# Kernel tuning notes

Measured on AMD Instinct MI355X. Metric: run time of the kernel, lower is better.

## Reference

```python
"""One inference step of a hybrid diffusion / flow-matching backbone (DEPTH layers).

Every layer: sandwich RMSNorm + adaLN modulation around (1) a parallel-head-group
token-mixing sub-layer and (2) a dense SwiGLU channel mixer. The mixing width
(= D_MODEL) is split into four equal head groups, all reading one combined input
projection of the same normalised, modulated input:
  A chunked spatial-gating MLP (4 groups x 64 ch, 128x128 position mixing per group)
  B short gated convolution (256 ch, centred depthwise width-3 conv)
  C Fourier mixing (4 channel groups x 64 ch, Re 2-D DFT over positions x channels)
  D multi-head latent attention (4 heads, low-rank KV, decoupled 2-D axial rotary key)
Their outputs are concatenated and passed through one output projection.
Context tokens share the weights, are modulated by c_ctx, and read only context;
latent tokens read all latent tokens plus all context tokens (MLA only; the other
mixers treat context and latent as separate sequences).

Inputs:
  x_prompt    (BATCH, SEQ, D_MODEL)                  context tokens of new requests
  x_sample    (DEC_BATCH, DEC_SEQ, D_MODEL)          noisy latent tokens (grid width GRID_W)
  cache_ckv   (DEC_BATCH, DEPTH, PAST_LEN, KV_LORA)  cached normalised MLA KV latents of the context
  cache_krope (DEC_BATCH, DEPTH, PAST_LEN, QK_ROPE)  cached MLA decoupled keys of the context (no position)
  c           (DEC_BATCH, D_MODEL)                   conditioning vectors of the denoising requests
  c_ctx       (D_MODEL,)                             learned context modulation vector
  weights stacked over DEPTH (see setup_inputs).
Output tuple:
  (y_prompt    (BATCH, SEQ, D_MODEL),
   y_sample    (DEC_BATCH, DEC_SEQ, D_MODEL),
   state_ckv   (BATCH, DEPTH, SEQ, KV_LORA),
   state_krope (BATCH, DEPTH, SEQ, QK_ROPE))
"""
import jax, jax.numpy as jnp
from jax import lax

D_MODEL = 1024
BATCH = 32
SEQ = 256
DEPTH = 4
DEC_BATCH = 4
DEC_SEQ = 4096
PAST_LEN = 256

GRID_W = 64
MIX_WIDTH = D_MODEL
GROUP_W = MIX_WIDTH // 4
A_GROUPS = 4
A_CH = GROUP_W // A_GROUPS
CHUNK = 128
B_WIDTH = GROUP_W
CONV_WIDTH = 3
C_GROUPS = 4
C_CH = GROUP_W // C_GROUPS
MLA_HEADS = 4
QK_NOPE = 64
QK_ROPE = 32
V_DIM = 64
Q_LORA = 192
KV_LORA = 128
ROPE_BASE = 10000.0
AXIS_ROPE = QK_ROPE // 2
Q_BLOCK = 128
FF_HIDDEN = ((8 * D_MODEL // 3 + 255) // 256) * 256
EPS = 1e-6
P_A = 2 * GROUP_W
P_B = 3 * B_WIDTH
P_C = GROUP_W
P_D = Q_LORA + KV_LORA + QK_ROPE
P_TOTAL = P_A + P_B + P_C + P_D
SPLITS = [GROUP_W, 2 * GROUP_W, 2 * GROUP_W + B_WIDTH, 2 * GROUP_W + 2 * B_WIDTH,
          2 * GROUP_W + 3 * B_WIDTH, 2 * GROUP_W + 3 * B_WIDTH + P_C]


def rmsnorm(x, g):
    xf = x.astype(jnp.float32)
    y = xf * lax.rsqrt(jnp.mean(xf * xf, axis=-1, keepdims=True) + EPS)
    return (y * g.astype(jnp.float32)).astype(x.dtype)


def modulation(cond, w_ada, b_ada):
    m = jax.nn.silu(cond) @ w_ada + b_ada
    if cond.ndim == 2:
        m = m[:, None, :]
    return jnp.split(m, 6, axis=-1)


def rope_2d_tables(n):
    rows = n // GRID_W
    row = jnp.repeat(jnp.arange(rows, dtype=jnp.float32), GRID_W)
    col = jnp.tile(jnp.arange(GRID_W, dtype=jnp.float32), rows)
    inv = ROPE_BASE ** (-jnp.arange(0, AXIS_ROPE, 2, dtype=jnp.float32) / AXIS_ROPE)
    ang = jnp.stack([row[:, None] * inv, col[:, None] * inv], axis=1)
    return jnp.cos(ang), jnp.sin(ang)


def apply_rope_2d(x, cos, sin):
    xf = x.astype(jnp.float32)
    xr = xf.reshape(*x.shape[:-1], 2, 2, AXIS_ROPE // 2)
    x1, x2 = xr[..., 0, :], xr[..., 1, :]
    extra = x.ndim - 3
    c = cos.reshape(cos.shape[0], *([1] * extra), 2, AXIS_ROPE // 2)
    s = sin.reshape(sin.shape[0], *([1] * extra), 2, AXIS_ROPE // 2)
    out = jnp.stack([x1 * c - x2 * s, x2 * c + x1 * s], axis=-2)
    return out.reshape(x.shape).astype(x.dtype)


def chunk_mlp(u, v, spat_w, spat_b):
    b, n, _ = v.shape
    vr = v.reshape(b, n // CHUNK, CHUNK, A_GROUPS, A_CH)
    mixed = jnp.einsum('gpq,bnqgc->bnpgc', spat_w, vr) + spat_b.T[None, None, :, :, None]
    return u * mixed.reshape(b, n, GROUP_W)


def short_conv(h, gate_b, gate_c, conv_w, conv_b):
    z = gate_c * h
    zp = jnp.pad(z, ((0, 0), (1, 1), (0, 0)))
    y = zp[:, :-2] * conv_w[0] + zp[:, 1:-1] * conv_w[1] + zp[:, 2:] * conv_w[2] + conv_b
    return gate_b * y


def fourier_mix(x):
    b, n, _ = x.shape
    xg = x.astype(jnp.float32).reshape(b, n, C_GROUPS, C_CH)
    y = jnp.fft.fft2(xg, axes=(1, 3), norm='ortho').real
    return y.reshape(b, n, GROUP_W).astype(x.dtype)


def mla_project(pd, g_q_lora, w_uq, g_kv_lora):
    b, n, _ = pd.shape
    cq, ckv, k_rope = jnp.split(pd, [Q_LORA, Q_LORA + KV_LORA], axis=-1)
    q = (rmsnorm(cq, g_q_lora) @ w_uq).reshape(b, n, MLA_HEADS, QK_NOPE + QK_ROPE)
    q_nope, q_rope = q[..., :QK_NOPE], q[..., QK_NOPE:]
    return q_nope, q_rope, rmsnorm(ckv, g_kv_lora), k_rope


def mla_expand(ckv, w_ukv):
    b, n, _ = ckv.shape
    kv = (ckv @ w_ukv).reshape(b, n, MLA_HEADS, QK_NOPE + V_DIM)
    return kv[..., :QK_NOPE], kv[..., QK_NOPE:]


def mla_attend(q_nope, q_rope, k_nope, k_rope, v):
    b, n = q_nope.shape[:2]
    nb = n // Q_BLOCK
    qn_b = q_nope.reshape(b, nb, Q_BLOCK, MLA_HEADS, QK_NOPE).swapaxes(0, 1)
    qr_b = q_rope.reshape(b, nb, Q_BLOCK, MLA_HEADS, QK_ROPE).swapaxes(0, 1)
    scale = (QK_NOPE + QK_ROPE) ** -0.5

    def block(args):
        qn_i, qr_i = args
        s = (jnp.einsum('bqhd,bkhd->bhqk', qn_i, k_nope, preferred_element_type=jnp.float32)
             + jnp.einsum('bqhr,bkr->bhqk', qr_i, k_rope, preferred_element_type=jnp.float32))
        p = jax.nn.softmax(s * scale, axis=-1).astype(v.dtype)
        return jnp.einsum('bhqk,bkhd->bqhd', p, v)

    o = lax.map(block, (qn_b, qr_b))
    return o.swapaxes(0, 1).reshape(b, n, MLA_HEADS * V_DIM)


def swiglu(h, w_gate_up, w_down):
    g, u = jnp.split(h @ w_gate_up, 2, axis=-1)
    return (jax.nn.silu(g) * u) @ w_down


def trunk_layer(x, cond, ctx_ckv, ctx_krope, w_ada, b_ada, g_pre_mix, g_post_mix,
                g_pre_ffn, g_post_ffn, w_in, spat_w, spat_b, conv_w, conv_b,
                g_q_lora, w_uq, g_kv_lora, w_ukv, w_out, w_gate_up, w_down):
    shift1, scale1, gate1, shift2, scale2, gate2 = modulation(cond, w_ada, b_ada)
    h = rmsnorm(x, g_pre_mix) * (1.0 + scale1) + shift1
    pa_u, pa_v, pb_h, pb_b, pb_c, pc, pd = jnp.split(h @ w_in, SPLITS, axis=-1)
    y_a = chunk_mlp(pa_u, pa_v, spat_w, spat_b)
    y_b = short_conv(pb_h, pb_b, pb_c, conv_w, conv_b)
    y_c = fourier_mix(pc)
    q_nope, q_rope, ckv, k_rope = mla_project(pd, g_q_lora, w_uq, g_kv_lora)
    if ctx_ckv is None:
        k_nope, v = mla_expand(ckv, w_ukv)
        y_d = mla_attend(q_nope, q_rope, k_nope, k_rope, v)
    else:
        cos, sin = rope_2d_tables(x.shape[1])
        q_rope = apply_rope_2d(q_rope, cos, sin)
        k_rope = apply_rope_2d(k_rope, cos, sin)
        k_nope, v = mla_expand(jnp.concatenate([ckv, ctx_ckv], axis=1), w_ukv)
        k_rope_all = jnp.concatenate([k_rope, ctx_krope], axis=1)
        y_d = mla_attend(q_nope, q_rope, k_nope, k_rope_all, v)
    mix = jnp.concatenate([y_a, y_b, y_c, y_d], axis=-1) @ w_out
    x = x + gate1 * rmsnorm(mix, g_post_mix)
    h2 = rmsnorm(x, g_pre_ffn) * (1.0 + scale2) + shift2
    x = x + gate2 * rmsnorm(swiglu(h2, w_gate_up, w_down), g_post_ffn)
    return x, ckv, k_rope


def setup_inputs(seed: int = 0) -> dict:
    key = jax.random.key(seed)
    ks = jax.random.split(key, 24)

    def nrm(k, shape, s):
        return jax.random.normal(k, shape, jnp.float32) * s

    return {
        'x_prompt': nrm(ks[0], (BATCH, SEQ, D_MODEL), 1.0),
        'x_sample': nrm(ks[1], (DEC_BATCH, DEC_SEQ, D_MODEL), 1.0),
        'cache_ckv': nrm(ks[2], (DEC_BATCH, DEPTH, PAST_LEN, KV_LORA), 1.0),
        'cache_krope': nrm(ks[3], (DEC_BATCH, DEPTH, PAST_LEN, QK_ROPE), 1.0),
        'c': nrm(ks[4], (DEC_BATCH, D_MODEL), 1.0),
        'c_ctx': nrm(ks[5], (D_MODEL,), 1.0),
        'w_ada': nrm(ks[6], (DEPTH, D_MODEL, 6 * D_MODEL), 0.5 * D_MODEL ** -0.5),
        'b_ada': nrm(ks[7], (DEPTH, 6 * D_MODEL), 0.01),
        'g_pre_mix': 1.0 + nrm(ks[8], (DEPTH, D_MODEL), 0.01),
        'g_post_mix': 1.0 + nrm(ks[9], (DEPTH, D_MODEL), 0.01),
        'g_pre_ffn': 1.0 + nrm(ks[10], (DEPTH, D_MODEL), 0.01),
        'g_post_ffn': 1.0 + nrm(ks[11], (DEPTH, D_MODEL), 0.01),
        'w_in': nrm(ks[12], (DEPTH, D_MODEL, P_TOTAL), D_MODEL ** -0.5),
        'spat_w': nrm(ks[13], (DEPTH, A_GROUPS, CHUNK, CHUNK), CHUNK ** -0.5),
        'spat_b': 1.0 + nrm(ks[14], (DEPTH, A_GROUPS, CHUNK), 0.01),
        'conv_w': nrm(ks[15], (DEPTH, CONV_WIDTH, B_WIDTH), CONV_WIDTH ** -0.5),
        'conv_b': nrm(ks[16], (DEPTH, B_WIDTH), 0.01),
        'g_q_lora': 1.0 + nrm(ks[17], (DEPTH, Q_LORA), 0.01),
        'w_uq': nrm(ks[18], (DEPTH, Q_LORA, MLA_HEADS * (QK_NOPE + QK_ROPE)), Q_LORA ** -0.5),
        'g_kv_lora': 1.0 + nrm(ks[19], (DEPTH, KV_LORA), 0.01),
        'w_ukv': nrm(ks[20], (DEPTH, KV_LORA, MLA_HEADS * (QK_NOPE + V_DIM)), KV_LORA ** -0.5),
        'w_out': nrm(ks[21], (DEPTH, MIX_WIDTH, D_MODEL), MIX_WIDTH ** -0.5),
        'w_gate_up': nrm(ks[22], (DEPTH, D_MODEL, 2 * FF_HIDDEN), D_MODEL ** -0.5),
        'w_down': nrm(ks[23], (DEPTH, FF_HIDDEN, D_MODEL), FF_HIDDEN ** -0.5),
    }


def reference(x_prompt, x_sample, cache_ckv, cache_krope, c, c_ctx, w_ada, b_ada,
              g_pre_mix, g_post_mix, g_pre_ffn, g_post_ffn, w_in, spat_w, spat_b,
              conv_w, conv_b, g_q_lora, w_uq, g_kv_lora, w_ukv, w_out, w_gate_up, w_down):
    y_prompt = x_prompt
    y_sample = x_sample
    ckv_list = []
    krope_list = []
    for l in range(DEPTH):
        lp = (w_ada[l], b_ada[l], g_pre_mix[l], g_post_mix[l], g_pre_ffn[l], g_post_ffn[l],
              w_in[l], spat_w[l], spat_b[l], conv_w[l], conv_b[l], g_q_lora[l], w_uq[l],
              g_kv_lora[l], w_ukv[l], w_out[l], w_gate_up[l], w_down[l])
        y_prompt, ckv_l, krope_l = trunk_layer(y_prompt, c_ctx, None, None, *lp)
        ckv_list.append(ckv_l)
        krope_list.append(krope_l)
        y_sample, _, _ = trunk_layer(y_sample, c, cache_ckv[:, l], cache_krope[:, l], *lp)
    state_ckv = jnp.stack(ckv_list, axis=1)
    state_krope = jnp.stack(krope_list, axis=1)
    return (y_prompt, y_sample, state_ckv, state_krope)
```

## Files before the change

kernel.hip:

```cpp
#include <hip/hip_runtime.h>
#include <hip/hip_cooperative_groups.h>
#include <cstdio>
#include <cstdint>
namespace cg = cooperative_groups;
namespace pg8 {
#define PG8_LAS __attribute__((address_space(3)))
typedef unsigned short bf16_t;
typedef short bf16x8 __attribute__((ext_vector_type(8)));
typedef float f32x4 __attribute__((ext_vector_type(4)));
typedef unsigned u32x4 __attribute__((ext_vector_type(4)));
constexpr int BM = 256, BK = 64, HALF = 128, HTB = HALF * BK * 2  , STAGE_BYTES = 8 * HTB, NXCD = 8, WGM = 8;

__host__ __device__ __forceinline__ int lds_byte(int r, int c) { const int st = (r >> 4) * 2 + (c >> 5), rr = r & 15, cc = c & 31, ob = rr * 64 + cc * 2; return st * 1024 + (ob ^ (((ob >> 9) & 1) << 5)); }
__host__ __device__ __forceinline__ void stage_rc(int b, int& R, int& C) { const int st = b / 1024, sb = b % 1024, swz = sb ^ (((sb >> 9) & 1) << 5); R = (st >> 1) * 16 + swz / 64; C = (st & 1) * 32 + (swz % 64) / 2; }
__host__ __device__ __forceinline__ int perm32(int rho) { const int n = rho >> 4, i = rho & 15; return 8 * (i >> 2) + 4 * n + (i & 3); }

struct Unit { int pm, pn; };
struct Gemm { const bf16_t* A; const bf16_t* Bt; int M, N, K; };

struct StaticOrder {
    int nM, nN, nwg, G, c;
    __host__ __device__ void init(int M, int N, int G_, int c_) { nM = M / BM; nN = N / BM; nwg = nM * nN; G = G_; c = c_; }
    __host__ __device__ bool next(int i, Unit& u) const {
        const long L = (long)i * G + c; if (L >= nwg) return false;
        int wgid = (int)L; { const int q = nwg / NXCD, r = nwg % NXCD, xcd = wgid % NXCD, off = wgid / NXCD; wgid = (xcd < r ? xcd * (q + 1) : r * (q + 1) + (xcd - r) * q) + off; }
        const int nig = WGM * nN, gid = wgid / nig, fm = gid * WGM, gsz = (nM - fm) < WGM ? (nM - fm) : WGM;
        u.pm = fm + ((wgid % nig) % gsz); u.pn = (wgid % nig) / gsz; return true;
    }
    __device__ __forceinline__ void a_ready(const Unit&) const {}
    __device__ __forceinline__ void done(const Unit&) const {}
};

__device__ __forceinline__ unsigned cvt_pk_bf16(float lo, float hi) { unsigned r; asm volatile("v_cvt_pk_bf16_f32 %0, %1, %2" : "=v"(r) : "v"(lo), "v"(hi)); return r; }
typedef float f32x2 __attribute__((ext_vector_type(2)));
struct EpiStore {
    static constexpr bool PERM = true, AFTER_DRAIN = false;
    bf16_t* O; int ldc; int ncols;
    __device__ __forceinline__ void operator()(const f32x4 (&acc)[2][2][4][2], const Unit& u, int wr, int wc, int fr, int fq) const {
        const int row0 = u.pm * BM + wr * 64 + fr; const int col0 = u.pn * BM + wc * 32 + 8 * fq;
#pragma unroll
        for (int ai = 0; ai < 2; ++ai)
#pragma unroll
            for (int m = 0; m < 4; ++m) { bf16_t* rowp = O + (size_t)(row0 + ai * HALF + m * 16) * ldc + col0;
#pragma unroll
                for (int bj = 0; bj < 2; ++bj) { const f32x4 v0 = acc[ai][bj][m][0], v1 = acc[ai][bj][m][1];
                    u32x4 w; w.x = cvt_pk_bf16(v0[0], v0[1]); w.y = cvt_pk_bf16(v0[2], v0[3]); w.z = cvt_pk_bf16(v1[0], v1[1]); w.w = cvt_pk_bf16(v1[2], v1[3]);
                    if (col0 + bj * HALF < ncols) *(u32x4*)(rowp + bj * HALF) = w; } }
    }
};
struct EpiStoreWT {
    static constexpr bool PERM = true, AFTER_DRAIN = false;
    bf16_t* O; int ldc; int ncols;
    __device__ __forceinline__ void operator()(const f32x4 (&acc)[2][2][4][2], const Unit& u, int wr, int wc, int fr, int fq) const {
        const int row0 = u.pm * BM + wr * 64 + fr; const int col0 = u.pn * BM + wc * 32 + 8 * fq;
#pragma unroll
        for (int ai = 0; ai < 2; ++ai)
#pragma unroll
            for (int m = 0; m < 4; ++m) { bf16_t* rowp = O + (size_t)(row0 + ai * HALF + m * 16) * ldc + col0;
#pragma unroll
                for (int bj = 0; bj < 2; ++bj) { const f32x4 v0 = acc[ai][bj][m][0], v1 = acc[ai][bj][m][1];
                    const unsigned long long lo = (unsigned long long)cvt_pk_bf16(v0[0], v0[1]) | ((unsigned long long)cvt_pk_bf16(v0[2], v0[3]) << 32);
                    const unsigned long long hi = (unsigned long long)cvt_pk_bf16(v1[0], v1[1]) | ((unsigned long long)cvt_pk_bf16(v1[2], v1[3]) << 32);
                    unsigned long long* q = (unsigned long long*)(rowp + bj * HALF);
                    __hip_atomic_store(q, lo, __ATOMIC_RELAXED, __HIP_MEMORY_SCOPE_AGENT); __hip_atomic_store(q + 1, hi, __ATOMIC_RELAXED, __HIP_MEMORY_SCOPE_AGENT); } }
    }
};
__device__ __forceinline__ float silu_mul(float g, float u) { return g * u * __builtin_amdgcn_rcpf(1.f + __expf(-g)); }
struct EpiSwiGLU {
    static constexpr bool PERM = true, AFTER_DRAIN = false;
    bf16_t* O; int ldc;
    __device__ __forceinline__ void operator()(const f32x4 (&acc)[2][2][4][2], const Unit& u, int wr, int wc, int fr, int fq) const {
        const int row0 = u.pm * BM + wr * 64 + fr; const int col0 = u.pn * HALF + wc * 32 + 8 * fq;
#pragma unroll
        for (int ai = 0; ai < 2; ++ai)
#pragma unroll
            for (int m = 0; m < 4; ++m) { bf16_t* rowp = O + (size_t)(row0 + ai * HALF + m * 16) * ldc + col0;
                const f32x4 g0 = acc[ai][0][m][0], g1 = acc[ai][0][m][1], u0 = acc[ai][1][m][0], u1 = acc[ai][1][m][1];
                u32x4 w; w.x = cvt_pk_bf16(silu_mul(g0[0], u0[0]), silu_mul(g0[1], u0[1])); w.y = cvt_pk_bf16(silu_mul(g0[2], u0[2]), silu_mul(g0[3], u0[3]));
                w.z = cvt_pk_bf16(silu_mul(g1[0], u1[0]), silu_mul(g1[1], u1[1])); w.w = cvt_pk_bf16(silu_mul(g1[2], u1[2]), silu_mul(g1[3], u1[3]));
                *(u32x4*)rowp = w; }
    }
};

struct PanelOrder {
    int nN, nwg, G, c; unsigned* cnt;
    __device__ void init(int M, int N, int G_, int c_, unsigned* cnt_) { nN = N / BM; nwg = (M / BM) * nN; G = G_; c = c_; cnt = cnt_; }
    __device__ bool next(int i, Unit& u) const { const long L = (long)i * G + c; if (L >= nwg) return false; u.pm = (int)L / nN; u.pn = (int)L % nN; return true; }
    __device__ __forceinline__ void a_ready(const Unit&) const {}
    __device__ __forceinline__ void done(const Unit& u) const {
        asm volatile("s_waitcnt vmcnt(0)" ::: "memory");
        if ((threadIdx.x & 63) == 0) __hip_atomic_fetch_add(cnt + u.pm, 1u, __ATOMIC_RELAXED, __HIP_MEMORY_SCOPE_AGENT);
    }
};
template <class Epi, class Sched, bool ALIGN_EPI = false, bool SP2 = false>
__device__ __forceinline__ void gemm_phase(PG8_LAS unsigned char* lds, const Gemm g, const Sched& S, const Epi& E) {
    int tid_ = threadIdx.x; asm volatile("" : "+v"(tid_));
    const int tid = tid_, wid = __builtin_amdgcn_readfirstlane(tid >> 6), lane = tid & 63, wr = wid >> 2, wc = wid & 3, fr = lane & 15, fq = lane >> 4;
    const int K = g.K, nt = K / BK;
    unsigned voffA[2], voffB[2];
#pragma unroll
    for (int i = 0; i < 2; ++i) { int R, C; stage_rc(tid * 16 + i * 8192, R, C); const int Rb = Epi::PERM ? ((R & ~31) + perm32(R & 31)) : R;
        voffA[i] = (unsigned)(R * K + C) * 2u; voffB[i] = (unsigned)(Rb * K + C) * 2u; }
    const size_t kstep = (size_t)(BK * 2);
    const size_t hstep = (size_t)HALF * K * 2;
    const size_t tstep = 2 * hstep;
    const unsigned ldsw = (unsigned)wid * 1024u;
    const int aoff = lds_byte(wr * 64 + fr, fq * 8), boff = lds_byte(wc * 32 + fr, fq * 8);
#define PG8_SA(b, h) (((b) * 2 + (h)) * HTB)
#define PG8_SB(b, h) ((4 + (b) * 2 + (h)) * HTB)
#define PG8_STAGE(bufoff, gbase, voff) do { _Pragma("unroll") for (int _i = 0; _i < 2; ++_i) \
        __builtin_amdgcn_global_load_lds((const unsigned*)((const char*)(gbase) + (voff)[_i]), (PG8_LAS unsigned*)(lds + (bufoff) + ldsw + _i * 8192), 16, 0, 0); } while (0)
#define PG8_LDA(dst, b, h) do { _Pragma("unroll") for (int m = 0; m < 4; ++m) _Pragma("unroll") for (int k = 0; k < 2; ++k) dst[m][k] = *(const PG8_LAS bf16x8*)(lds + PG8_SA(b, h) + aoff + m * 2048 + k * 1024); } while (0)
#define PG8_LDB(dst, b, h) do { _Pragma("unroll") for (int n = 0; n < 2; ++n) _Pragma("unroll") for (int k = 0; k < 2; ++k) dst[n][k] = *(const PG8_LAS bf16x8*)(lds + PG8_SB(b, h) + boff + n * 2048 + k * 1024); } while (0)
#define PG8_MMA(ai, bj, At, Bt) do { __builtin_amdgcn_s_setprio(1); _Pragma("unroll") for (int m = 0; m < 4; ++m) _Pragma("unroll") for (int n = 0; n < 2; ++n) _Pragma("unroll") for (int k = 0; k < 2; ++k) \
        acc[ai][bj][m][n] = __builtin_amdgcn_mfma_f32_16x16x32_bf16(Bt[n][k], At[m][k], acc[ai][bj][m][n], 0, 0, 0); __builtin_amdgcn_s_setprio(0); } while (0)
#define PG8_WAIT_V(n) asm volatile("s_waitcnt vmcnt(" #n ")" ::: "memory")
#define PG8_WAIT_L(n) asm volatile("s_waitcnt lgkmcnt(" #n ")" ::: "memory")
#define PG8_BAR __builtin_amdgcn_s_barrier()
#define PG8_SCHED __builtin_amdgcn_sched_barrier(0)
    Unit cur, nxt; int ui = 0;
    if (!S.next(0, cur)) return;
    f32x4 acc[2][2][4][2];
#pragma unroll
    for (int a = 0; a < 2; ++a)
#pragma unroll
        for (int b = 0; b < 2; ++b)
#pragma unroll
            for (int m = 0; m < 4; ++m)
#pragma unroll
                for (int n = 0; n < 2; ++n) acc[a][b][m][n] = (f32x4){0.f, 0.f, 0.f, 0.f};
    bf16x8 At[4][2], B0[2][2], B1[2][2];
    const char* cA = (const char*)g.A + (size_t)cur.pm * tstep; const char* cB = (const char*)g.Bt + (size_t)cur.pn * tstep;
    S.a_ready(cur);
    if constexpr (SP2) {
        PG8_STAGE(PG8_SB(0, 0), cB, voffB); PG8_STAGE(PG8_SB(0, 1), cB + hstep, voffB); PG8_STAGE(PG8_SA(0, 0), cA, voffA); PG8_STAGE(PG8_SA(0, 1), cA + hstep, voffA);
        if (wr == 1) PG8_BAR;
        PG8_WAIT_V(2); PG8_BAR;
        PG8_STAGE(PG8_SB(1, 0), cB + kstep, voffB); PG8_STAGE(PG8_SA(1, 0), cA + kstep, voffA); PG8_STAGE(PG8_SB(1, 1), cB + hstep + kstep, voffB);
        PG8_WAIT_V(6); PG8_BAR;
    } else {
        PG8_STAGE(PG8_SB(0, 0), cB, voffB); PG8_STAGE(PG8_SA(0, 0), cA, voffA); PG8_STAGE(PG8_SB(0, 1), cB + hstep, voffB); PG8_STAGE(PG8_SA(0, 1), cA + hstep, voffA);
        if (wr == 1) PG8_BAR;
        PG8_WAIT_V(4); PG8_BAR;
        PG8_STAGE(PG8_SB(1, 0), cB + kstep, voffB); PG8_STAGE(PG8_SA(1, 0), cA + kstep, voffA); PG8_STAGE(PG8_SB(1, 1), cB + hstep + kstep, voffB);
        PG8_WAIT_V(6); PG8_BAR;
    }
    for (;;) {
        const bool has_next = S.next(ui + 1, nxt);
        const char* nA = has_next ? (const char*)g.A + (size_t)nxt.pm * tstep : cA; const char* nB = has_next ? (const char*)g.Bt + (size_t)nxt.pn * tstep : cB;
        for (int t = 0; t < nt; t += 2) {
            const bool last = (t == nt - 2);
            const char* a1 = cA + (size_t)(t + 1) * kstep;
            const char* a2 = last ? nA : cA + (size_t)(t + 2) * kstep; const char* b2 = last ? nB : cB + (size_t)(t + 2) * kstep;
            const char* a3 = a2 + kstep; const char* b3 = b2 + kstep;
            if (last && has_next) S.a_ready(nxt);
            if constexpr (SP2) {
            PG8_LDB(B0, 0, 0); PG8_LDB(B1, 0, 1); PG8_SCHED; PG8_LDA(At, 0, 0); PG8_STAGE(PG8_SA(1, 1), a1 + hstep, voffA);
            PG8_WAIT_V(8); PG8_WAIT_L(0); PG8_BAR; PG8_MMA(0, 0, At, B0); PG8_MMA(0, 1, At, B1); PG8_BAR; PG8_SCHED;
            PG8_LDA(At, 0, 1); PG8_STAGE(PG8_SB(0, 0), b2, voffB); PG8_STAGE(PG8_SB(0, 1), b2 + hstep, voffB); PG8_STAGE(PG8_SA(0, 0), a2, voffA);
            PG8_WAIT_V(8); PG8_WAIT_L(0); PG8_BAR; PG8_MMA(1, 0, At, B0); PG8_MMA(1, 1, At, B1); PG8_BAR; PG8_SCHED;
            PG8_LDB(B0, 1, 0); PG8_LDB(B1, 1, 1); PG8_SCHED; PG8_LDA(At, 1, 0); PG8_STAGE(PG8_SA(0, 1), a2 + hstep, voffA);
            PG8_WAIT_V(8); PG8_WAIT_L(0); PG8_BAR; PG8_MMA(0, 0, At, B0); PG8_MMA(0, 1, At, B1); PG8_BAR; PG8_SCHED;
            PG8_LDA(At, 1, 1); PG8_STAGE(PG8_SB(1, 0), b3, voffB); PG8_STAGE(PG8_SB(1, 1), b3 + hstep, voffB); PG8_STAGE(PG8_SA(1, 0), a3, voffA);
            PG8_WAIT_V(8); PG8_WAIT_L(0); PG8_BAR; PG8_MMA(1, 0, At, B0); PG8_MMA(1, 1, At, B1); PG8_BAR; PG8_SCHED;
            } else {
            PG8_LDB(B0, 0, 0); PG8_SCHED; PG8_LDA(At, 0, 0); PG8_STAGE(PG8_SA(1, 1), a1 + hstep, voffA);
            PG8_WAIT_L(8); PG8_BAR; PG8_WAIT_L(0); PG8_MMA(0, 0, At, B0); PG8_BAR; PG8_SCHED;
            PG8_LDB(B1, 0, 1); PG8_STAGE(PG8_SB(0, 0), b2, voffB);
            PG8_BAR; PG8_WAIT_L(0); PG8_MMA(0, 1, At, B1); PG8_BAR;
            PG8_LDA(At, 0, 1); PG8_STAGE(PG8_SA(0, 0), a2, voffA);
            PG8_BAR; PG8_WAIT_L(0); PG8_MMA(1, 0, At, B0); PG8_BAR; PG8_SCHED;
            PG8_STAGE(PG8_SB(0, 1), b2 + hstep, voffB);
            PG8_WAIT_V(6); PG8_BAR; PG8_MMA(1, 1, At, B1); PG8_BAR;
            PG8_LDB(B0, 1, 0); PG8_SCHED; PG8_LDA(At, 1, 0); PG8_STAGE(PG8_SA(0, 1), a2 + hstep, voffA);
            PG8_WAIT_L(8); PG8_BAR; PG8_WAIT_L(0); PG8_MMA(0, 0, At, B0); PG8_BAR; PG8_SCHED;
            PG8_LDB(B1, 1, 1); PG8_STAGE(PG8_SB(1, 0), b3, voffB);
            PG8_BAR; PG8_WAIT_L(0); PG8_MMA(0, 1, At, B1); PG8_BAR;
            PG8_LDA(At, 1, 1); PG8_STAGE(PG8_SA(1, 0), a3, voffA);
            PG8_BAR; PG8_WAIT_L(0); PG8_MMA(1, 0, At, B0); PG8_BAR; PG8_SCHED;
            PG8_STAGE(PG8_SB(1, 1), b3 + hstep, voffB);
            PG8_WAIT_V(6); PG8_BAR; PG8_MMA(1, 1, At, B1); PG8_BAR;
            }
        }
        if constexpr (ALIGN_EPI) { if (wr == 0) PG8_BAR; }
        if constexpr (!Epi::AFTER_DRAIN) { E(acc, cur, wr, wc, fr, fq); S.done(cur); }
        if (!has_next) break;
#pragma unroll
        for (int a = 0; a < 2; ++a)
#pragma unroll
            for (int b = 0; b < 2; ++b)
#pragma unroll
                for (int m = 0; m < 4; ++m)
#pragma unroll
                    for (int n = 0; n < 2; ++n) acc[a][b][m][n] = (f32x4){0.f, 0.f, 0.f, 0.f};
        cur = nxt; cA = nA; cB = nB; ++ui;
        if constexpr (ALIGN_EPI) { if (wr == 1) PG8_BAR; }
    }
    PG8_WAIT_V(0);
    if constexpr (!ALIGN_EPI) { if (wr == 0) PG8_BAR; }
    PG8_BAR;
    if constexpr (Epi::AFTER_DRAIN) { E.fused(acc, cur, wr, wc, fr, fq, lds, wid, lane); S.done(cur); }
#undef PG8_SA
#undef PG8_SB
#undef PG8_STAGE
// ... 148 lines not shown
                for (int i = C.tid; i < 1280; i += NTHREADS) { const int j = i >> 8, c2 = i & 255; float sum = p.in[I_BADA][l * 6144 + cb * 256 + c2];
#pragma unroll
                    for (int ww = 0; ww < 8; ++ww) sum += red[ww * 1280 + i];
                    ((float*)(C.ws + WS_MOD))[(size_t)(l * 5 + j) * 6144 + cb * 256 + c2] = sum; }
                __syncthreads();
            }
        }
        __syncthreads();
    }
    {
        const int gt = C.bid * NTHREADS + C.tid, GT = C.G * NTHREADS;
        for (int i = gt; i < 4 * 65536; i += GT) { const int l = i >> 16, e = i & 65535; ((bf16_t*)(C.wl(l) + WL_SP))[e] = (bf16_t)f2bf(p.in[I_SPW][i]); }
        for (int i = gt; i < 4 * 160 * 1024 / 2; i += GT) { const int l = i / (160 * 512), e = i % (160 * 512); ((unsigned*)(C.wl(l) + WL_IN + (size_t)NP * D * 2))[e] = 0u; }
        for (int i = gt; i < 128 * 64; i += GT) { const int m = i >> 6, c = i & 63; const int idx = ((m & 63) * c) & 63; const float a = (float)idx / 32.f;
            ((bf16_t*)(C.ws + WS_F64))[i] = (bf16_t)f2bf(m < 64 ? cospif(a) : sinpif(a)); }
        for (int i = gt; i < 64 * 128; i += GT) { const int k = i >> 7, K = i & 127; const int idx = (k * (K & 63)) & 63; const float a = (float)idx / 32.f; const float cv = cospif(a), sv = sinpif(a);
            ((bf16_t*)(C.ws + WS_T64R))[i] = (bf16_t)f2bf(K < 64 ? cv : -sv);
            ((bf16_t*)(C.ws + WS_T64I))[i] = (bf16_t)f2bf(K < 64 ? -sv : -cv);
            ((bf16_t*)(C.ws + WS_T64B))[i] = (bf16_t)f2bf(K < 64 ? cv : sv); }
        for (int i = gt; i < 256 * 512; i += GT) { const int k = i >> 9, K = i & 511; const int idx = (k * (K & 255)) & 255; const float a = (float)idx / 128.f;
            ((bf16_t*)(C.ws + WS_T256))[i] = (bf16_t)f2bf(K < 256 ? cospif(a) : -sinpif(a)); }
        for (int i = gt; i < 4096; i += GT) { const float a = (float)i / 2048.f; ((f32x2*)(C.ws + WS_TW))[i] = (f32x2){cospif(a), sinpif(a)}; }
        for (int i = gt; i < 512; i += GT) { const int pos = i >> 3, f = i & 7; const float inv = powf(10000.f, -(float)f / 8.f); const float ang = (float)pos * inv;
            ((f32x2*)(C.ws + WS_ROPE))[i] = (f32x2){cosf(ang), sinf(ang)}; }
    }
}

__device__ __forceinline__ void load_row_f32(const float* rowp, int lane, f32x4 (&v)[4]) {
#pragma unroll
    for (int j = 0; j < 4; ++j) v[j] = *(const f32x4*)(rowp + 4 * lane + 256 * j);
}
__device__ __forceinline__ void load_row_bf16(const bf16_t* rowp, int lane, f32x4 (&v)[4]) {
#pragma unroll
    for (int j = 0; j < 4; ++j) { const u32x2 w = *(const u32x2*)(rowp + 4 * lane + 256 * j); v[j] = (f32x4){bflo(w.x), bfhi(w.x), bflo(w.y), bfhi(w.y)}; }
}
__device__ __forceinline__ float row_rstd(const f32x4 (&v)[4]) {
    float s = 0.f;
#pragma unroll
    for (int j = 0; j < 4; ++j) s += (v[j][0] * v[j][0] + v[j][1] * v[j][1]) + (v[j][2] * v[j][2] + v[j][3] * v[j][3]);
    return 1.f / sqrtf(wave_sum(s) * (1.f / 1024.f) + EPS);
}
__device__ __forceinline__ void norm_mod_store(const f32x4 (&x)[4], const float* g, const float* scale, const float* shift, bf16_t* orow, int lane) {
    const float rs = row_rstd(x);
#pragma unroll
    for (int j = 0; j < 4; ++j) { const int c = 4 * lane + 256 * j; const f32x4 gv = *(const f32x4*)(g + c), sv = *(const f32x4*)(scale + c), hv = *(const f32x4*)(shift + c);
        const f32x4 h = x[j] * rs * gv * (1.f + sv) + hv; *(u32x2*)(orow + c) = pk4(h); }
}
__device__ __forceinline__ const float* xin_row(const Ctx& C, int layer, int r) {
    if (layer > 0) return C.p.out + OUT_X + (size_t)r * D;
    size_t za = 0, zb = 0; asm volatile("" : "+s"(za), "+s"(zb));
    const float* a = C.p.in[I_XP] + za; const float* b = C.p.in[I_XS] + zb;
    return r < M_CTX ? a + (size_t)r * D : b + (size_t)(r - M_CTX) * D;
}
__device__ __forceinline__ void phase_norm0(const Ctx& C) {
    const int gw = C.bid * NWAVES + C.wave, NGW = C.G * NWAVES;
    bf16_t* H = (bf16_t*)(C.ws + WS_R1);
    f32x4 xn[4]; load_row_f32(xin_row(C, 0, gw), C.lane, xn);
    for (int r = gw; r < M; r += NGW) { f32x4 x[4];
#pragma unroll
        for (int j = 0; j < 4; ++j) x[j] = xn[j];
        if (r + NGW < M) load_row_f32(xin_row(C, 0, r + NGW), C.lane, xn);
        const int mi = mod_of_row(r);
        norm_mod_store(x, C.p.in[I_GPM], C.mod(0, mi, 1), C.mod(0, mi, 0), H + (size_t)r * D, C.lane); }
}
template <int which  > __device__ __forceinline__ void phase_post(const Ctx& C, int layer) {
    const int gw = C.bid * NWAVES + C.wave, NGW = C.G * NWAVES;
    const bf16_t* T = (const bf16_t*)(C.ws + (which == 0 ? WS_R2 : WS_MLA));
    bf16_t* H = (bf16_t*)(C.ws + WS_R1);
    const float* gpost = (which == 0 ? C.p.in[I_GPOM] : C.p.in[I_GPOF]) + layer * D;
    const bool do_next = (which == 0) || (layer + 1 < DEPTH);
    const int nl = which == 0 ? layer : layer + 1;
    const float* gnext = (which == 0 ? C.p.in[I_GPF] : C.p.in[I_GPM]) + (nl < DEPTH ? nl : 0) * D;
    f32x4 tn[4], xn[4];
    load_row_bf16(T + (size_t)gw * D, C.lane, tn); load_row_f32(which == 0 ? xin_row(C, layer, gw) : C.p.out + OUT_X + (size_t)gw * D, C.lane, xn);
    for (int r = gw; r < M; r += NGW) {
        const int mi = mod_of_row(r);
        f32x4 t[4], x[4];
#pragma unroll
        for (int j = 0; j < 4; ++j) { t[j] = tn[j]; x[j] = xn[j]; }
        if (r + NGW < M) { const int rn = r + NGW; load_row_bf16(T + (size_t)rn * D, C.lane, tn); load_row_f32(which == 0 ? xin_row(C, layer, rn) : C.p.out + OUT_X + (size_t)rn * D, C.lane, xn); }
        const float rs = row_rstd(t); const float* gate = C.mod(layer, mi, which == 0 ? 2 : 5);
        float* xo = C.p.out + OUT_X + (size_t)r * D;
#pragma unroll
        for (int j = 0; j < 4; ++j) { const int c = 4 * C.lane + 256 * j; const f32x4 gv = *(const f32x4*)(gpost + c), ga = *(const f32x4*)(gate + c);
            x[j] = x[j] + ga * (t[j] * rs * gv); *(f32x4*)(xo + c) = x[j]; }
        if (do_next) norm_mod_store(x, gnext, C.mod(nl, mi, which == 0 ? 4 : 1), C.mod(nl, mi, which == 0 ? 3 : 0), H + (size_t)r * D, C.lane);
    }
}

__device__ __forceinline__ void unit_chunk_mlp(const Ctx& C, int layer, int u) {
    const int chunk = u >> 2, g = u & 3, r0 = chunk * 128;
    const bf16_t* PROJ = (const bf16_t*)(C.ws + WS_R2); bf16_t* MIX = (bf16_t*)(C.ws + WS_R1);
    constexpr int VS = 136;
    LAS bf16_t* Vt = (LAS bf16_t*)C.lds;
    { const int q = C.tid >> 2, c0 = (C.tid & 3) * 16; const bf16_t* src = PROJ + (size_t)(r0 + q) * NP + PC_V + g * 64 + c0;
      const bf16x8 v0 = *(const bf16x8*)src, v1 = *(const bf16x8*)(src + 8);
#pragma unroll
      for (int j = 0; j < 8; ++j) { Vt[(c0 + j) * VS + q] = (bf16_t)v0[j]; Vt[(c0 + 8 + j) * VS + q] = (bf16_t)v1[j]; } }
    __syncthreads();
    const int l15 = C.lane & 15, hq = C.lane >> 4, w = C.wave;
    const bf16_t* Wg = (const bf16_t*)(C.wl(layer) + WL_SP) + (size_t)g * 128 * 128;
    bf16x8 bw[4];
#pragma unroll
    for (int ks = 0; ks < 4; ++ks) bw[ks] = *(const bf16x8*)(Wg + (size_t)(w * 16 + l15) * 128 + ks * 32 + 8 * hq);
    const int p = w * 16 + l15; const float bias = C.p.in[I_SPB][(layer * 4 + g) * 128 + p];
#pragma unroll
    for (int ct = 0; ct < 4; ++ct) {
        f32x4 acc = {0.f, 0.f, 0.f, 0.f};
#pragma unroll
        for (int ks = 0; ks < 4; ++ks) { const bf16x8 a = *(const LAS bf16x8*)(Vt + (ct * 16 + l15) * VS + ks * 32 + 8 * hq); acc = mma16(a, bw[ks], acc); }
        const int cc = g * 64 + ct * 16 + 4 * hq; const u32x2 uw = *(const u32x2*)(PROJ + (size_t)(r0 + p) * NP + PC_U + cc);
        f32x4 o; o[0] = bflo(uw.x) * (acc[0] + bias); o[1] = bfhi(uw.x) * (acc[1] + bias); o[2] = bflo(uw.y) * (acc[2] + bias); o[3] = bfhi(uw.y) * (acc[3] + bias);
        *(u32x2*)(MIX + (size_t)(r0 + p) * D + cc) = pk4(o);
    }
    __syncthreads();
}
__device__ __forceinline__ void unit_conv(const Ctx& C, int layer, int u) {
    const bf16_t* PROJ = (const bf16_t*)(C.ws + WS_R2); bf16_t* MIX = (bf16_t*)(C.ws + WS_R1);
    const float* cw = C.p.in[I_CVW] + layer * 3 * 256; const float* cb = C.p.in[I_CVB] + layer * 256;
    for (int it = 0; it < 8; ++it) {
        const int item = it * NTHREADS + C.tid, t = item >> 5, ch = (item & 31) * 8, r = u * 128 + t;
        const int pos = r < M_CTX ? (r & 255) : ((r - M_CTX) & 4095), len = r < M_CTX ? 256 : 4096;
        const bf16_t* base = PROJ + (size_t)r * NP;
        const bf16x8 h1 = *(const bf16x8*)(base + PC_H + ch), c1 = *(const bf16x8*)(base + PC_C + ch), gb = *(const bf16x8*)(base + PC_B + ch);
        bf16x8 h0 = h1, c0 = c1, h2 = h1, c2 = c1; const bool hasp = pos > 0, hasn = pos < len - 1;
        if (hasp) { h0 = *(const bf16x8*)(base - NP + PC_H + ch); c0 = *(const bf16x8*)(base - NP + PC_C + ch); }
        if (hasn) { h2 = *(const bf16x8*)(base + NP + PC_H + ch); c2 = *(const bf16x8*)(base + NP + PC_C + ch); }
        float o[8];
#pragma unroll
        for (int j = 0; j < 8; ++j) {
            const float z0 = hasp ? bf1((bf16_t)h0[j]) * bf1((bf16_t)c0[j]) : 0.f, z1 = bf1((bf16_t)h1[j]) * bf1((bf16_t)c1[j]), z2 = hasn ? bf1((bf16_t)h2[j]) * bf1((bf16_t)c2[j]) : 0.f;
            const float y = z0 * cw[ch + j] + z1 * cw[256 + ch + j] + z2 * cw[512 + ch + j] + cb[ch + j];
            o[j] = bf1((bf16_t)gb[j]) * y; }
// ... 346 lines not shown
            asm volatile("s_waitcnt vmcnt(0)" ::: "memory");
            const unsigned og = xb_add(&bar[XB_TOP], 1u);
            const unsigned tg = og / nx;
            if (og + 1u == (tg + 1u) * nx) xb_add(&bar[XB_TOPGEN], 1u);
            else XB_SPIN(xb_ld(&bar[XB_TOPGEN]) == tg, bar);
            __builtin_amdgcn_fence(__ATOMIC_ACQUIRE, "agent");
            xb_add(&bar[XB_XGEN(b.x)], 1u);
            asm volatile("s_waitcnt vmcnt(0)" ::: "memory");
        } else {
            XB_SPIN(xb_ld(&bar[XB_XGEN(b.x)]) == gen, bar);
            __builtin_amdgcn_fence(__ATOMIC_ACQUIRE, "agent");
            asm volatile("s_waitcnt vmcnt(0)" ::: "memory");
        }
    }
    __syncthreads();
}

__global__ void __launch_bounds__(NTHREADS, 2) mk_fwd(Params p) {
    extern __shared__ __attribute__((aligned(16))) unsigned char lds_raw[];
    cg::grid_group grid = cg::this_grid();
    Ctx C; C.p = p; C.lds = (LAS unsigned char*)lds_raw; C.tid = threadIdx.x; C.lane = C.tid & 63; C.wave = __builtin_amdgcn_readfirstlane(C.tid >> 6); C.bid = blockIdx.x; C.G = gridDim.x; C.ws = p.ws;

    volatile LAS unsigned* bst = (volatile LAS unsigned*)(C.lds + LDS_BYTES - 64);
    if (threadIdx.x < 2) bst[threadIdx.x] = 0u;
    __syncthreads();
    const XcdBarrier bar = xcd_barrier_post((unsigned*)(p.ws + WS_BAR), bst);
    C.refresh(); phase_prologue(C);
    grid.sync();
    C.refresh(); phase_norm0(C);
    xcd_barrier(bar);
#pragma unroll 1
    for (int layer = 0; layer < DEPTH; ++layer) {
        { C.refresh(); bf16_t* R1 = (bf16_t*)(C.ws + WS_R1); bf16_t* R2 = (bf16_t*)(C.ws + WS_R2); unsigned char* wl = C.wl(layer); pg8::Gemm g{R1, (const bf16_t*)(wl + WL_IN), M, NPP, D}; pg8::StaticOrder S; S.init(M, NPP, C.G, C.bid); pg8::EpiStore E{R2, NP, NP};
          pg8::gemm_phase<pg8::EpiStore, pg8::StaticOrder, true, true>(C.lds, g, S, E); }
        xcd_barrier(bar);
        C.refresh();
        for (int u = C.bid; u < 768 + 192 + 128 + 128 + 200; u += C.G) {
            C.refresh();
            if (u < 768) unit_chunk_mlp(C, layer, u);
            else if (u < 960) unit_conv(C, layer, u - 768);
            else if (u < 1088) unit_fourier_ctx(C, u - 960);
            else if (u < 1216) unit_fourier_lat1(C, u - 1088);
            else unit_mla_prep(C, layer, u - 1216);
        }
        xcd_barrier(bar);
        C.refresh();
        for (int u = C.bid; u < 512; u += C.G) {
            C.refresh();
            if (u < 256) unit_attention(C, 128 + u);
            else if (u < 384) unit_attention(C, u - 256);
            else unit_fourier_lat2(C, u - 384);
        }
        xcd_barrier(bar);
        { C.refresh(); bf16_t* R1 = (bf16_t*)(C.ws + WS_R1); bf16_t* R2 = (bf16_t*)(C.ws + WS_R2); unsigned char* wl = C.wl(layer); pg8::Gemm g{R1, (const bf16_t*)(wl + WL_OUT), M, D, D}; pg8::StaticOrder S; S.init(M, D, C.G, C.bid); pg8::EpiStore E{R2, D, D};
          pg8::gemm_phase<pg8::EpiStore, pg8::StaticOrder, true, true>(C.lds, g, S, E); }
        xcd_barrier(bar);
        C.refresh(); phase_post<0>(C, layer);
        xcd_barrier(bar);
        { C.refresh(); bf16_t* R1 = (bf16_t*)(C.ws + WS_R1); bf16_t* R2 = (bf16_t*)(C.ws + WS_R2); unsigned char* wl = C.wl(layer); pg8::Gemm g{R1, (const bf16_t*)(wl + WL_GU), M, 2 * FF, D}; pg8::StaticOrder S; S.init(M, 2 * FF, C.G, C.bid); pg8::EpiSwiGLU E{R2, FF};
          pg8::gemm_phase<pg8::EpiSwiGLU, pg8::StaticOrder, true, true>(C.lds, g, S, E); }
        xcd_barrier(bar);
        { C.refresh(); bf16_t* R2 = (bf16_t*)(C.ws + WS_R2); bf16_t* R3 = (bf16_t*)(C.ws + WS_MLA); unsigned char* wl = C.wl(layer); pg8::Gemm g{R2, (const bf16_t*)(wl + WL_DN), M, D, FF}; pg8::StaticOrder S; S.init(M, D, C.G, C.bid); pg8::EpiStore E{R3, D, D};
          pg8::gemm_phase<pg8::EpiStore, pg8::StaticOrder, true, true>(C.lds, g, S, E);
          if (C.G == 256 && layer + 1 < DEPTH && C.bid >= 128) { C.refresh(); transpose_items(C, (layer + 1) * TI_L + (C.bid - 128), 128, (layer + 2) * TI_L); } }
        xcd_barrier(bar);
        C.refresh(); phase_post<1>(C, layer);
        if (layer + 1 < DEPTH) xcd_barrier(bar);
    }
}

extern "C" void kernel_launch(void* const* d_in, const int* in_sizes, int n_in, void* d_out, int out_size, void* d_ws, size_t ws_size, hipStream_t stream) {
    static int grid = 0;
    if (grid == 0) {
        if (n_in != 24 || ws_size < WS_END) { fprintf(stderr, "kernel_launch: need 24 inputs and %zu bytes of workspace; got %d, %zu\n", (size_t)WS_END, n_in, ws_size); grid = -1; return; }
        int dev = 0, cus = 0, per_cu = 0;
        if (hipGetDevice(&dev) != hipSuccess || hipDeviceGetAttribute(&cus, hipDeviceAttributeMultiprocessorCount, dev) != hipSuccess) { grid = -1; return; }
        if (hipFuncSetAttribute((const void*)mk_fwd, hipFuncAttributeMaxDynamicSharedMemorySize, LDS_BYTES) != hipSuccess) { fprintf(stderr, "kernel_launch: hipFuncSetAttribute failed\n"); grid = -1; return; }
        if (hipOccupancyMaxActiveBlocksPerMultiprocessor(&per_cu, (const void*)mk_fwd, NTHREADS, LDS_BYTES) != hipSuccess || per_cu < 1) fprintf(stderr, "kernel_launch: occupancy query says %d blocks per CU\n", per_cu);
        (void)hipGetLastError();
        grid = cus;
    }
    if (grid < 0) return;
    Params p{};
    for (int i = 0; i < 24; ++i) p.in[i] = (const float*)d_in[i];
    p.out = (float*)d_out; p.ws = (unsigned char*)d_ws;
    if (hipMemsetAsync((char*)d_ws + WS_BAR, 0, WS_BAR_BYTES, stream) != hipSuccess) { fprintf(stderr, "kernel_launch: memset failed\n"); return; }
    void* args[] = {&p};
    hipError_t e = hipLaunchCooperativeKernel((const void*)mk_fwd, dim3(grid), dim3(NTHREADS), args, LDS_BYTES, stream);
    if (e != hipSuccess) fprintf(stderr, "kernel_launch: cooperative launch failed: %s (grid %d)\n", hipGetErrorString(e), grid);
}
```

Before: 3.731 ms.

## Split-K the tail tiles of out and down GEMMs to balance 256-block waves

For the output-projection and FFN down GEMMs (384 tiles over 256 blocks), a new schedule gives every block one full tile and then splits the remaining 128 tiles' K range in half across two blocks. The second half writes to a separate buffer, and the following post-norm phase adds the two partials for rows past the split point. The aim is to remove the half-empty second wave of tiles. The transpose side-work moves from after the down GEMM to after the gate-up GEMM, where it runs on 192 blocks. In exchange the split tiles cost extra bf16 partial writes and reads, and each partial is rounded to bf16 before the sum.

```diff
diff --git a/kernel.hip b/kernel.hip
--- a/kernel.hip
+++ b/kernel.hip
@@ -15,7 +15,7 @@
 __host__ __device__ __forceinline__ void stage_rc(int b, int& R, int& C) { const int st = b / 1024, sb = b % 1024, swz = sb ^ (((sb >> 9) & 1) << 5); R = (st >> 1) * 16 + swz / 64; C = (st & 1) * 32 + (swz % 64) / 2; }
 __host__ __device__ __forceinline__ int perm32(int rho) { const int n = rho >> 4, i = rho & 15; return 8 * (i >> 2) + 4 * n + (i & 3); }
 
-struct Unit { int pm, pn; };
+struct Unit { int pm, pn; int kh, nt, koff; };
 struct Gemm { const bf16_t* A; const bf16_t* Bt; int M, N, K; };
 
 struct StaticOrder {
@@ -25,7 +25,7 @@
         const long L = (long)i * G + c; if (L >= nwg) return false;
         int wgid = (int)L; { const int q = nwg / NXCD, r = nwg % NXCD, xcd = wgid % NXCD, off = wgid / NXCD; wgid = (xcd < r ? xcd * (q + 1) : r * (q + 1) + (xcd - r) * q) + off; }
         const int nig = WGM * nN, gid = wgid / nig, fm = gid * WGM, gsz = (nM - fm) < WGM ? (nM - fm) : WGM;
-        u.pm = fm + ((wgid % nig) % gsz); u.pn = (wgid % nig) / gsz; return true;
+        u.pm = fm + ((wgid % nig) % gsz); u.pn = (wgid % nig) / gsz; u.kh = 0; u.nt = 0; u.koff = 0; return true;
     }
     __device__ __forceinline__ void a_ready(const Unit&) const {}
     __device__ __forceinline__ void done(const Unit&) const {}
@@ -85,11 +85,39 @@
 struct PanelOrder {
     int nN, nwg, G, c; unsigned* cnt;
     __device__ void init(int M, int N, int G_, int c_, unsigned* cnt_) { nN = N / BM; nwg = (M / BM) * nN; G = G_; c = c_; cnt = cnt_; }
-    __device__ bool next(int i, Unit& u) const { const long L = (long)i * G + c; if (L >= nwg) return false; u.pm = (int)L / nN; u.pn = (int)L % nN; return true; }
+    __device__ bool next(int i, Unit& u) const { const long L = (long)i * G + c; if (L >= nwg) return false; u.pm = (int)L / nN; u.pn = (int)L % nN; u.kh = 0; u.nt = 0; u.koff = 0; return true; }
     __device__ __forceinline__ void a_ready(const Unit&) const {}
     __device__ __forceinline__ void done(const Unit& u) const {
         asm volatile("s_waitcnt vmcnt(0)" ::: "memory");
         if ((threadIdx.x & 63) == 0) __hip_atomic_fetch_add(cnt + u.pm, 1u, __ATOMIC_RELAXED, __HIP_MEMORY_SCOPE_AGENT);
+    }
+};
+
+struct SplitTailOrder {
+    int G, c, ntf; bool split;
+    __device__ void init(int K, int G_, int c_) { G = G_; c = c_; ntf = K / BK; split = (G_ == 256); }
+    __device__ bool next(int i, Unit& u) const {
+        if (!split) { const long L = (long)i * G + c; if (L >= 384) return false; u.pm = (int)L >> 2; u.pn = (int)L & 3; u.kh = 0; u.nt = 0; u.koff = 0; return true; }
+        if (i == 0) { const int t = (c & 7) * 32 + (c >> 3); u.pm = t >> 2; u.pn = t & 3; u.kh = 0; u.nt = 0; u.koff = 0; return true; }
+        if (i == 1) { const int t = 256 + (c & 7) * 16 + (c >> 4); u.pm = t >> 2; u.pn = t & 3; u.kh = (c >> 3) & 1; u.nt = ntf / 2; u.koff = u.kh * (ntf / 2) * BK * 2; return true; }
+        return false;
+    }
+    __device__ __forceinline__ void a_ready(const Unit&) const {}
+    __device__ __forceinline__ void done(const Unit&) const {}
+};
+struct EpiStoreSplit {
+    static constexpr bool PERM = true, AFTER_DRAIN = false;
+    bf16_t* O; bf16_t* O1; int ldc;
+    __device__ __forceinline__ void operator()(const f32x4 (&acc)[2][2][4][2], const Unit& u, int wr, int wc, int fr, int fq) const {
+        const int row0 = u.pm * BM + wr * 64 + fr; const int col0 = u.pn * BM + wc * 32 + 8 * fq; bf16_t* base = u.kh ? O1 : O;
+#pragma unroll
+        for (int ai = 0; ai < 2; ++ai)
+#pragma unroll
+            for (int m = 0; m < 4; ++m) { bf16_t* rowp = base + (size_t)(row0 + ai * HALF + m * 16) * ldc + col0;
+#pragma unroll
+                for (int bj = 0; bj < 2; ++bj) { const f32x4 v0 = acc[ai][bj][m][0], v1 = acc[ai][bj][m][1];
+                    u32x4 w; w.x = cvt_pk_bf16(v0[0], v0[1]); w.y = cvt_pk_bf16(v0[2], v0[3]); w.z = cvt_pk_bf16(v1[0], v1[1]); w.w = cvt_pk_bf16(v1[2], v1[3]);
+                    *(u32x4*)(rowp + bj * HALF) = w; } }
     }
 };
 template <class Epi, class Sched, bool ALIGN_EPI = false, bool SP2 = false>
@@ -130,7 +158,7 @@
 #pragma unroll
                 for (int n = 0; n < 2; ++n) acc[a][b][m][n] = (f32x4){0.f, 0.f, 0.f, 0.f};
     bf16x8 At[4][2], B0[2][2], B1[2][2];
-    const char* cA = (const char*)g.A + (size_t)cur.pm * tstep; const char* cB = (const char*)g.Bt + (size_t)cur.pn * tstep;
+    const char* cA = (const char*)g.A + (size_t)cur.pm * tstep + cur.koff; const char* cB = (const char*)g.Bt + (size_t)cur.pn * tstep + cur.koff;
     S.a_ready(cur);
     if constexpr (SP2) {
         PG8_STAGE(PG8_SB(0, 0), cB, voffB); PG8_STAGE(PG8_SB(0, 1), cB + hstep, voffB); PG8_STAGE(PG8_SA(0, 0), cA, voffA); PG8_STAGE(PG8_SA(0, 1), cA + hstep, voffA);
@@ -147,9 +175,10 @@
     }
     for (;;) {
         const bool has_next = S.next(ui + 1, nxt);
-        const char* nA = has_next ? (const char*)g.A + (size_t)nxt.pm * tstep : cA; const char* nB = has_next ? (const char*)g.Bt + (size_t)nxt.pn * tstep : cB;
-        for (int t = 0; t < nt; t += 2) {
-            const bool last = (t == nt - 2);
+        const char* nA = has_next ? (const char*)g.A + (size_t)nxt.pm * tstep + nxt.koff : cA; const char* nB = has_next ? (const char*)g.Bt + (size_t)nxt.pn * tstep + nxt.koff : cB;
+        const int ntc = cur.nt ? cur.nt : nt;
+        for (int t = 0; t < ntc; t += 2) {
+            const bool last = (t == ntc - 2);
             const char* a1 = cA + (size_t)(t + 1) * kstep;
             const char* a2 = last ? nA : cA + (size_t)(t + 2) * kstep; const char* b2 = last ? nB : cB + (size_t)(t + 2) * kstep;
             const char* a3 = a2 + kstep; const char* b3 = b2 + kstep;
@@ -404,6 +433,13 @@
     const float* a = C.p.in[I_XP] + za; const float* b = C.p.in[I_XS] + zb;
     return r < M_CTX ? a + (size_t)r * D : b + (size_t)(r - M_CTX) * D;
 }
+constexpr int SPLIT_ROW0 = 16384;
+__device__ __forceinline__ void load_T(const bf16_t* T, const bf16_t* T1, bool split, int r, int lane, f32x4 (&v)[4]) {
+    load_row_bf16(T + (size_t)r * D, lane, v);
+    if (split && r >= SPLIT_ROW0) { f32x4 w[4]; load_row_bf16(T1 + (size_t)r * D, lane, w);
+#pragma unroll
+        for (int j = 0; j < 4; ++j) v[j] = v[j] + w[j]; }
+}
 __device__ __forceinline__ void phase_norm0(const Ctx& C) {
     const int gw = C.bid * NWAVES + C.wave, NGW = C.G * NWAVES;
     bf16_t* H = (bf16_t*)(C.ws + WS_R1);
@@ -418,19 +454,21 @@
 template <int which  > __device__ __forceinline__ void phase_post(const Ctx& C, int layer) {
     const int gw = C.bid * NWAVES + C.wave, NGW = C.G * NWAVES;
     const bf16_t* T = (const bf16_t*)(C.ws + (which == 0 ? WS_R2 : WS_MLA));
+    const bf16_t* T1 = T + (size_t)M * D - (size_t)SPLIT_ROW0 * D;
+    const bool split = (C.G == 256);
     bf16_t* H = (bf16_t*)(C.ws + WS_R1);
     const float* gpost = (which == 0 ? C.p.in[I_GPOM] : C.p.in[I_GPOF]) + layer * D;
     const bool do_next = (which == 0) || (layer + 1 < DEPTH);
     const int nl = which == 0 ? layer : layer + 1;
     const float* gnext = (which == 0 ? C.p.in[I_GPF] : C.p.in[I_GPM]) + (nl < DEPTH ? nl : 0) * D;
     f32x4 tn[4], xn[4];
-    load_row_bf16(T + (size_t)gw * D, C.lane, tn); load_row_f32(which == 0 ? xin_row(C, layer, gw) : C.p.out + OUT_X + (size_t)gw * D, C.lane, xn);
+    load_T(T, T1, split, gw, C.lane, tn); load_row_f32(which == 0 ? xin_row(C, layer, gw) : C.p.out + OUT_X + (size_t)gw * D, C.lane, xn);
     for (int r = gw; r < M; r += NGW) {
         const int mi = mod_of_row(r);
         f32x4 t[4], x[4];
 #pragma unroll
         for (int j = 0; j < 4; ++j) { t[j] = tn[j]; x[j] = xn[j]; }
-        if (r + NGW < M) { const int rn = r + NGW; load_row_bf16(T + (size_t)rn * D, C.lane, tn); load_row_f32(which == 0 ? xin_row(C, layer, rn) : C.p.out + OUT_X + (size_t)rn * D, C.lane, xn); }
+        if (r + NGW < M) { const int rn = r + NGW; load_T(T, T1, split, rn, C.lane, tn); load_row_f32(which == 0 ? xin_row(C, layer, rn) : C.p.out + OUT_X + (size_t)rn * D, C.lane, xn); }
         const float rs = row_rstd(t); const float* gate = C.mod(layer, mi, which == 0 ? 2 : 5);
         float* xo = C.p.out + OUT_X + (size_t)r * D;
 #pragma unroll
@@ -883,17 +921,17 @@
             else unit_fourier_lat2(C, u - 384);
         }
         xcd_barrier(bar);
-        { C.refresh(); bf16_t* R1 = (bf16_t*)(C.ws + WS_R1); bf16_t* R2 = (bf16_t*)(C.ws + WS_R2); unsigned char* wl = C.wl(layer); pg8::Gemm g{R1, (const bf16_t*)(wl + WL_OUT), M, D, D}; pg8::StaticOrder S; S.init(M, D, C.G, C.bid); pg8::EpiStore E{R2, D, D};
-          pg8::gemm_phase<pg8::EpiStore, pg8::StaticOrder, true, true>(C.lds, g, S, E); }
+        { C.refresh(); bf16_t* R1 = (bf16_t*)(C.ws + WS_R1); bf16_t* R2 = (bf16_t*)(C.ws + WS_R2); unsigned char* wl = C.wl(layer); pg8::Gemm g{R1, (const bf16_t*)(wl + WL_OUT), M, D, D}; pg8::SplitTailOrder S; S.init(D, C.G, C.bid); pg8::EpiStoreSplit E{R2, R2 + (size_t)M * D - (size_t)SPLIT_ROW0 * D, D};
+          pg8::gemm_phase<pg8::EpiStoreSplit, pg8::SplitTailOrder, true, true>(C.lds, g, S, E); }
         xcd_barrier(bar);
         C.refresh(); phase_post<0>(C, layer);
         xcd_barrier(bar);
         { C.refresh(); bf16_t* R1 = (bf16_t*)(C.ws + WS_R1); bf16_t* R2 = (bf16_t*)(C.ws + WS_R2); unsigned char* wl = C.wl(layer); pg8::Gemm g{R1, (const bf16_t*)(wl + WL_GU), M, 2 * FF, D}; pg8::StaticOrder S; S.init(M, 2 * FF, C.G, C.bid); pg8::EpiSwiGLU E{R2, FF};
-          pg8::gemm_phase<pg8::EpiSwiGLU, pg8::StaticOrder, true, true>(C.lds, g, S, E); }
+          pg8::gemm_phase<pg8::EpiSwiGLU, pg8::StaticOrder, true, true>(C.lds, g, S, E);
+          if (C.G == 256 && layer + 1 < DEPTH && C.bid >= 64) { C.refresh(); transpose_items(C, (layer + 1) * TI_L + (C.bid - 64), 192, (layer + 2) * TI_L); } }
         xcd_barrier(bar);
-        { C.refresh(); bf16_t* R2 = (bf16_t*)(C.ws + WS_R2); bf16_t* R3 = (bf16_t*)(C.ws + WS_MLA); unsigned char* wl = C.wl(layer); pg8::Gemm g{R2, (const bf16_t*)(wl + WL_DN), M, D, FF}; pg8::StaticOrder S; S.init(M, D, C.G, C.bid); pg8::EpiStore E{R3, D, D};
-          pg8::gemm_phase<pg8::EpiStore, pg8::StaticOrder, true, true>(C.lds, g, S, E);
-          if (C.G == 256 && layer + 1 < DEPTH && C.bid >= 128) { C.refresh(); transpose_items(C, (layer + 1) * TI_L + (C.bid - 128), 128, (layer + 2) * TI_L); } }
+        { C.refresh(); bf16_t* R2 = (bf16_t*)(C.ws + WS_R2); bf16_t* R3 = (bf16_t*)(C.ws + WS_MLA); unsigned char* wl = C.wl(layer); pg8::Gemm g{R2, (const bf16_t*)(wl + WL_DN), M, D, FF}; pg8::SplitTailOrder S; S.init(FF, C.G, C.bid); pg8::EpiStoreSplit E{R3, R3 + (size_t)M * D - (size_t)SPLIT_ROW0 * D, D};
+          pg8::gemm_phase<pg8::EpiStoreSplit, pg8::SplitTailOrder, true, true>(C.lds, g, S, E); }
         xcd_barrier(bar);
         C.refresh(); phase_post<1>(C, layer);
         if (layer + 1 < DEPTH) xcd_barrier(bar);
```

After: 3.652 ms. -2.1%, faster.
